# Optimization experiments

Hardware: AMD Instinct MI355X
Metric: run time of the kernel (lower is better)

## Reference

```python
import math
import jax, jax.numpy as jnp
from jax import lax

D_MODEL = 1024
BATCH = 8
SEQ = 2048
DEPTH = 4
DEC_BATCH = 128
DEC_SEQ = 8
PAST_LEN = 16384

N_MIXERS = 3
N_LAYERS_A = (DEPTH + 2) // 3
N_LAYERS_B = (DEPTH + 1) // 3
N_LAYERS_C = DEPTH // 3
D_FF = 4 * D_MODEL
CONV_W = 4
NORM_EPS = 1e-6

D_LRU = D_MODEL
LRU_BLOCKS = 8
LRU_BLOCK = D_LRU // LRU_BLOCKS
LRU_C = 8.0

D_SSM = 2 * D_MODEL
SSM_HEADDIM = 64
SSM_HEADS = D_SSM // SSM_HEADDIM
SSM_GROUPS = 8
SSM_HPG = SSM_HEADS // SSM_GROUPS
SSM_STATE = 128
SSM_CONV_DIM = D_SSM + 2 * SSM_GROUPS * SSM_STATE
SSM_IN = D_SSM + SSM_CONV_DIM + SSM_HEADS
SSM_CHUNK = 128
SSM_NORM_EPS = 1e-5

RWKV_HEAD = 64
RWKV_HEADS = D_MODEL // RWKV_HEAD
D_DECAY_LORA = 64
D_AAA_LORA = 64
D_GATE_LORA = 128
GN_EPS = 64e-5


def rmsnorm(x, w):
    xf = x.astype(jnp.float32)
    y = xf * lax.rsqrt(jnp.mean(xf * xf, axis=-1, keepdims=True) + NORM_EPS)
    return (y * w.astype(jnp.float32)).astype(x.dtype)


def causal_conv(x, buf, w, b):
    L = x.shape[1]
    xp = jnp.concatenate([buf.astype(x.dtype), x], axis=1)
    y = b + xp[:, 0:L] * w[0]
    for k in range(1, CONV_W):
        y = y + xp[:, k:k + L] * w[k]
    return y, xp[:, -(CONV_W - 1):]


def _lin_combine(e1, e2):
    a1, b1 = e1
    a2, b2 = e2
    return a1 * a2, a2 * b1 + b2


def rglru_mixer(u, conv_buf, h0, start_pos, w_in, conv_w, conv_b, w_r, b_r, w_i, b_i, lam, w_out):
    bsz, L, _ = u.shape
    f32 = jnp.float32
    xb, gate = jnp.split(u @ w_in, 2, axis=-1)
    xc, new_buf = causal_conv(xb, conv_buf, conv_w, conv_b)
    xblk = xc.reshape(bsz, L, LRU_BLOCKS, LRU_BLOCK)
    r = jax.nn.sigmoid(jnp.einsum("blhi,hij->blhj", xblk, w_r).reshape(bsz, L, D_LRU) + b_r)
    i = jax.nn.sigmoid(jnp.einsum("blhi,hij->blhj", xblk, w_i).reshape(bsz, L, D_LRU) + b_i)
    log_a = -LRU_C * r.astype(f32) * jax.nn.softplus(-lam.astype(f32))
    reset = ((start_pos + jnp.arange(L)) == 0)[None, :, None]
    a = jnp.where(reset, 0.0, jnp.exp(log_a))
    mult = jnp.where(reset, 1.0, jnp.sqrt(-jnp.expm1(2.0 * log_a)))
    bterm = mult * (i * xc).astype(f32)
    bterm = bterm.at[:, 0].add(a[:, 0] * h0.astype(f32))
    _, h = lax.associative_scan(_lin_combine, (a, bterm), axis=1)
    y = (h * jax.nn.gelu(gate.astype(f32))).astype(u.dtype)
    return y @ w_out, new_buf, h[:, -1].astype(h0.dtype)


def ssd_chunked(x, dt, A, B, C, s0):
    f32 = jnp.float32
    bsz, L = x.shape[:2]
    q = SSM_CHUNK if L % SSM_CHUNK == 0 else L
    nc = L // q
    xc = x.reshape(bsz, nc, q, SSM_GROUPS, SSM_HPG, SSM_HEADDIM).astype(f32)
    dtc = dt.reshape(bsz, nc, q, SSM_GROUPS, SSM_HPG).astype(f32)
    Bc = B.reshape(bsz, nc, q, SSM_GROUPS, SSM_STATE).astype(f32)
    Cc = C.reshape(bsz, nc, q, SSM_GROUPS, SSM_STATE).astype(f32)
    acs = jnp.cumsum(dtc * A, axis=2)
    xdt = xc * dtc[..., None]
    seg = acs[:, :, :, None] - acs[:, :, None, :]
    mask = jnp.tril(jnp.ones((q, q), bool))[:, :, None, None]
    Ldec = jnp.exp(jnp.where(mask, seg, -jnp.inf))
    CB = jnp.einsum("bcign,bcjgn->bcijg", Cc, Bc)
    y_diag = jnp.einsum("bcijg,bcijge,bcjgep->bcigep", CB, Ldec, xdt)
    decay_end = jnp.exp(acs[:, :, -1:] - acs)
    st = jnp.einsum("bcjgn,bcjge,bcjgep->bcgepn", Bc, decay_end, xdt)
    chunk_decay = jnp.exp(acs[:, :, -1])

    def step(s, inp):
        dec, st_c = inp
        return s * dec[..., None, None] + st_c, s

    s_fin, s_start = lax.scan(step, s0.astype(f32),
                              (jnp.moveaxis(chunk_decay, 1, 0), jnp.moveaxis(st, 1, 0)))
    s_start = jnp.moveaxis(s_start, 0, 1)
    y_off = jnp.einsum("bcign,bcige,bcgepn->bcigep", Cc, jnp.exp(acs), s_start)
    y = (y_diag + y_off).reshape(bsz, L, SSM_GROUPS, SSM_HPG, SSM_HEADDIM)
    return y, s_fin


def mamba2_mixer(u, conv_buf, ssm0, w_in, conv_w, conv_b, dt_bias, a_log, d_skip, norm_w, w_out):
    bsz, L, _ = u.shape
    f32 = jnp.float32
    z, xbc, dt = jnp.split(u @ w_in, [D_SSM, D_SSM + SSM_CONV_DIM], axis=-1)
    xbc, new_buf = causal_conv(xbc, conv_buf, conv_w, conv_b)
    xbc = jax.nn.silu(xbc)
    xs, Bm, Cm = jnp.split(xbc, [D_SSM, D_SSM + SSM_GROUPS * SSM_STATE], axis=-1)
    xs = xs.reshape(bsz, L, SSM_GROUPS, SSM_HPG, SSM_HEADDIM)
    Bm = Bm.reshape(bsz, L, SSM_GROUPS, SSM_STATE)
    Cm = Cm.reshape(bsz, L, SSM_GROUPS, SSM_STATE)
    dt = jax.nn.softplus(dt.astype(f32) + dt_bias.astype(f32)).reshape(bsz, L, SSM_GROUPS, SSM_HPG)
    A = -jnp.exp(a_log.astype(f32)).reshape(SSM_GROUPS, SSM_HPG)
    s0 = ssm0.reshape(bsz, SSM_GROUPS, SSM_HPG, SSM_HEADDIM, SSM_STATE)
    y, s_fin = ssd_chunked(xs, dt, A, Bm, Cm, s0)
    y = y + d_skip.astype(f32).reshape(SSM_GROUPS, SSM_HPG, 1) * xs.astype(f32)
    yg = (y.reshape(bsz, L, D_SSM) * jax.nn.silu(z.astype(f32))).reshape(bsz, L, SSM_GROUPS, D_SSM // SSM_GROUPS)
    yg = yg * lax.rsqrt(jnp.mean(yg * yg, axis=-1, keepdims=True) + SSM_NORM_EPS)
    yg = (yg.reshape(bsz, L, D_SSM) * norm_w.astype(f32)).astype(u.dtype)
    s_fin = s_fin.reshape(bsz, SSM_HEADS, SSM_HEADDIM, SSM_STATE).astype(ssm0.dtype)
    return yg @ w_out, new_buf, s_fin


def rwkv7_mixer(u, shift0, wkv0, mu, w_rkv, w0, w_w1, w_w2, a0, w_a1, w_a2, w_g1, w_g2,
                k_k, k_a, r_k, lnx_w, lnx_b, w_out):
    bsz, L, _ = u.shape
    f32 = jnp.float32
    prev = jnp.concatenate([shift0[:, None].astype(u.dtype), u[:, :-1]], axis=1)
    xm = u[None] + (prev - u)[None] * mu[:, None, None, :]
    r, k, v = jnp.einsum("sbld,sde->sble", xm[:3], w_rkv)
    xw, xa, xg = xm[3], xm[4], xm[5]
    w_log = -jax.nn.softplus(-(w0 + jnp.tanh(xw @ w_w1) @ w_w2)) - 0.5
    decay = jnp.exp(-jnp.exp(w_log.astype(f32)))
    a = jax.nn.sigmoid(a0 + (xa @ w_a1) @ w_a2)
    g = jax.nn.sigmoid(xg @ w_g1) @ w_g2

    def heads(t):
        return t.reshape(bsz, L, RWKV_HEADS, RWKV_HEAD).astype(f32)

    kk = heads(k * k_k)
    kk = kk / jnp.maximum(jnp.linalg.norm(kk, axis=-1, keepdims=True), 1e-12)
    k = k * (1.0 + (a - 1.0) * k_a)
    r_h, k_h, v_h, a_h, w_h = heads(r), heads(k), heads(v), heads(a), heads(decay)

    def step(S, inp):
        r_t, k_t, v_t, kk_t, a_t, w_t = inp
        sa = jnp.einsum("bhvk,bhk->bhv", S, kk_t)
        S = (S * w_t[:, :, None, :] - sa[..., None] * (kk_t * a_t)[:, :, None, :]
             + v_t[..., None] * k_t[:, :, None, :])
        return S, jnp.einsum("bhvk,bhk->bhv", S, r_t)

    seq = tuple(jnp.moveaxis(t, 1, 0) for t in (r_h, k_h, v_h, kk, a_h, w_h))
    S_fin, o = lax.scan(step, wkv0.astype(f32), seq)
    o = jnp.moveaxis(o, 0, 1)
    mean = jnp.mean(o, axis=-1, keepdims=True)
    var = jnp.mean(jnp.square(o - mean), axis=-1, keepdims=True)
    o = ((o - mean) * lax.rsqrt(var + GN_EPS)).reshape(bsz, L, D_MODEL) * lnx_w + lnx_b
    bonus = (jnp.sum(r_h * k_h * r_k, axis=-1, keepdims=True) * v_h).reshape(bsz, L, D_MODEL)
    out = ((o + bonus) * g).astype(u.dtype)
    return out @ w_out, u[:, -1], S_fin.astype(wkv0.dtype)


def sqrelu_mlp(u, w1, w2):
    return jnp.square(jax.nn.relu(u @ w1)) @ w2


def run_trunk(x, lru_conv, lru_h, ssm_conv, ssm_state, rw_shift, rw_wkv, start_pos, p):
    n_lc, n_lh, n_sc, n_ss, n_rs, n_rw = [], [], [], [], [], []
    ia = ib = ic = 0
    for layer in range(DEPTH):
        u = rmsnorm(x, p["norm_mix"][layer])
        kind = layer % N_MIXERS
        if kind == 0:
            out, cb, h = rglru_mixer(u, lru_conv[ia], lru_h[ia], start_pos,
                                     p["lru_w_in"][ia], p["lru_conv_w"][ia], p["lru_conv_b"][ia],
                                     p["lru_w_r"][ia], p["lru_b_r"][ia], p["lru_w_i"][ia], p["lru_b_i"][ia],
                                     p["lru_lambda"][ia], p["lru_w_out"][ia])
            n_lc.append(cb)
            n_lh.append(h)
            ia += 1
        elif kind == 1:
            out, cb, s = mamba2_mixer(u, ssm_conv[ib], ssm_state[ib],
                                      p["ssm_w_in"][ib], p["ssm_conv_w"][ib], p["ssm_conv_b"][ib],
                                      p["ssm_dt_bias"][ib], p["ssm_a_log"][ib], p["ssm_d"][ib],
                                      p["ssm_norm_w"][ib], p["ssm_w_out"][ib])
            n_sc.append(cb)
            n_ss.append(s)
            ib += 1
        else:
            out, sh, S = rwkv7_mixer(u, rw_shift[ic], rw_wkv[ic],
                                     p["rwkv_mu"][ic], p["rwkv_w_rkv"][ic], p["rwkv_w0"][ic],
                                     p["rwkv_w_w1"][ic], p["rwkv_w_w2"][ic], p["rwkv_a0"][ic],
                                     p["rwkv_w_a1"][ic], p["rwkv_w_a2"][ic], p["rwkv_w_g1"][ic],
                                     p["rwkv_w_g2"][ic], p["rwkv_k_k"][ic], p["rwkv_k_a"][ic],
                                     p["rwkv_r_k"][ic], p["rwkv_lnx_w"][ic], p["rwkv_lnx_b"][ic],
                                     p["rwkv_w_out"][ic])
            n_rs.append(sh)
            n_rw.append(S)
            ic += 1
        x = x + out.astype(x.dtype)
        x = x + sqrelu_mlp(rmsnorm(x, p["norm_ffn"][layer]), p["ffn_w1"][layer], p["ffn_w2"][layer]).astype(x.dtype)
# ... rest of the reference not shown
```

## Files before the change

### kernel.hip

```cpp
#include <hip/hip_runtime.h>
#include <hip/hip_cooperative_groups.h>
#include <stdint.h>
#include <stdio.h>
#include <string.h>
namespace cg = cooperative_groups;

typedef unsigned short bf16_t;
typedef __attribute__((ext_vector_type(8))) short bf16x8;
typedef __attribute__((ext_vector_type(16))) float f32x16;

#define DI __device__ __forceinline__

constexpr int T_ = 17408;
constexpr int TP_ = 16384;
constexpr int NTHR = 256;
constexpr int MT_ = T_ / 128;

enum {
  I_XP = 0, I_XS, I_ST_LC, I_ST_LH, I_ST_SC, I_ST_SS, I_ST_RS, I_ST_RW,
  I_NMIX, I_NFFN, I_NFIN,
  I_LRU_WIN, I_LRU_CW, I_LRU_CB, I_LRU_WR, I_LRU_BR, I_LRU_WI, I_LRU_BI, I_LRU_LAM, I_LRU_WOUT,
  I_SSM_WIN, I_SSM_CW, I_SSM_CB, I_SSM_DTB, I_SSM_ALOG, I_SSM_D, I_SSM_NW, I_SSM_WOUT,
  I_RW_MU, I_RW_WRKV, I_RW_W0, I_RW_WW1, I_RW_WW2, I_RW_A0, I_RW_WA1, I_RW_WA2, I_RW_WG1, I_RW_WG2,
  I_RW_KK, I_RW_KA, I_RW_RK, I_RW_LNW, I_RW_LNB, I_RW_WOUT,
// ... 298 lines not shown
  const bf16_t* A2p = MIX ? (j.A2 + (size_t)(m0 + lrow) * j.lda + kc * 8 + (size_t)kt0 * 64) : nullptr;
  const bf16_t* Bp = j.Bt + (size_t)(n0 + lrow) * j.ldb + kc * 8 + (size_t)kt0 * 64;
  const size_t astep = (size_t)32 * j.lda, bstep = (size_t)32 * j.ldb;
  const bool bv0 = (n0 + lrow) < j.nvalid, bv1 = (n0 + lrow + 32) < j.nvalid;
  const bool bv2 = (n0 + lrow + 64) < j.nvalid, bv3 = (n0 + lrow + 96) < j.nvalid;
  const uint4 z4 = make_uint4(0, 0, 0, 0);

#define LD1(s, i, kt)                                                                 \
  qa##s##i = *(const uint4*)(Ap + i * astep + (kt) * 64);                             \
  if (MIX) qc##s##i = *(const uint4*)(A2p + i * astep + (kt) * 64);                   \
  qb##s##i = z4;                                                                      \
  if (bv##i) qb##s##i = *(const uint4*)(Bp + i * bstep + (kt) * 64);
#define GLOAD(s, kt) { LD1(s, 0, kt) LD1(s, 1, kt) LD1(s, 2, kt) LD1(s, 3, kt) }
#define ST1(s, i, As_, Bs_)                                                           \
  if (MIX) {                                                                          \
    float f1[8], f2[8]; unpack8(qa##s##i, f1); unpack8(qc##s##i, f2);                 \
    _Pragma("unroll") for (int e = 0; e < 8; ++e) f1[e] = f1[e] + (f2[e] - f1[e]) * mu8[e]; \
    qa##s##i = pack8(f1);                                                             \
  }                                                                                   \
  *(uint4*)(As_ + (lrow + 32 * i) * 144 + kc * 16) = qa##s##i;                        \
  *(uint4*)(Bs_ + (lrow + 32 * i) * 144 + kc * 16) = qb##s##i;
#define SSTORE(s, kt, buf)                                                            \
  {                                                                                   \
    char* As_ = smem + (buf) * 36864; char* Bs_ = As_ + 18432;                        \
    float mu8[8];                                                                     \
    if (MIX) load8f(j.mu + (kt0 + (kt)) * 64 + kc * 8, mu8);                          \
    ST1(s, 0, As_, Bs_) ST1(s, 1, As_, Bs_) ST1(s, 2, As_, Bs_) ST1(s, 3, As_, Bs_)   \
  }
#define LOADF(F, ks)                                                                  \
  bf16x8 F##a0 = *(const bf16x8*)(ap + (ks) * 32);                                    \
  bf16x8 F##a1 = *(const bf16x8*)(ap + 32 * 144 + (ks) * 32);                         \
  bf16x8 F##b0 = *(const bf16x8*)(bp + (ks) * 32);                                    \
  bf16x8 F##b1 = *(const bf16x8*)(bp + 32 * 144 + (ks) * 32);
#define MFMA4(F)                                                                      \
  acc[0][0] = mfma32(F##a0, F##b0, acc[0][0]);                                        \
  acc[0][1] = mfma32(F##a0, F##b1, acc[0][1]);                                        \
  acc[1][0] = mfma32(F##a1, F##b0, acc[1][0]);                                        \
  acc[1][1] = mfma32(F##a1, F##b1, acc[1][1]);
#define COMPUTE(buf)                                                                  \
  {                                                                                   \
    const char* As_ = smem + (buf) * 36864; const char* Bs_ = As_ + 18432;            \
    const char* ap = As_ + (wm * 64 + r32) * 144 + hh * 16;                           \
    const char* bp = Bs_ + (wn * 64 + r32) * 144 + hh * 16;                           \
    LOADF(f0, 0) LOADF(f1, 1)                                                         \
    __builtin_amdgcn_sched_barrier(0);                                                \
    MFMA4(f0)                                                                         \
    LOADF(f2, 2)                                                                      \
    __builtin_amdgcn_sched_barrier(0);                                                \
    MFMA4(f1)                                                                         \
    LOADF(f3, 3)                                                                      \
    __builtin_amdgcn_sched_barrier(0);                                                \
    MFMA4(f2)                                                                         \
    __builtin_amdgcn_sched_barrier(0);                                                \
    MFMA4(f3)                                                                         \
    __builtin_amdgcn_sched_barrier(0);                                                \
  }

  qa10 = qa11 = qa12 = qa13 = qb10 = qb11 = qb12 = qb13 = z4;
  if (MIX) {
    GLOAD(0, 0);
    SSTORE(0, 0, 0);
    __syncthreads();
    for (int i = 0; i < nk; ++i) {
      if (i + 1 < nk) GLOAD(0, i + 1);
      if (i & 1) { COMPUTE(1); } else { COMPUTE(0); }
      if (i + 1 < nk) { if (i & 1) { SSTORE(0, i + 1, 0); } else { SSTORE(0, i + 1, 1); } }
      __syncthreads();
    }
  } else if (nk == 1) {
    GLOAD(0, 0);
    SSTORE(0, 0, 0);
    __syncthreads();
    COMPUTE(0);
    __syncthreads();
  } else {
    GLOAD(0, 0);
    GLOAD(1, 1);
    SSTORE(0, 0, 0);
    __syncthreads();
#pragma unroll 1
    for (int i = 0; i + 2 < nk; i += 2) {
      GLOAD(0, i + 2);
      COMPUTE(0);
      SSTORE(1, i + 1, 1);
      __syncthreads();
      GLOAD(1, i + 3);
      COMPUTE(1);
      SSTORE(0, i + 2, 0);
      __syncthreads();
    }
    COMPUTE(0);
    SSTORE(1, nk - 1, 1);
    __syncthreads();
    COMPUTE(1);
    __syncthreads();
  }
#undef LD1
#undef ST1
#undef LOADF
#undef MFMA4
#undef GLOAD
#undef SSTORE
#undef COMPUTE

  if (EPI == EPI_GATES) {
    const int ch = (n0 >> 7) * 64 + wn * 32 + r32;
    const float br = j.x0[ch], bi = j.x1[ch];
    const float spl = softplusf_(-j.x2[ch]);
    const bf16_t* XC = (const bf16_t*)j.o1;
    float* AA = (float*)j.o0;
    float* BBp = AA + (size_t)T_ * 1024;
#pragma unroll
    for (int mi = 0; mi < 2; ++mi)
#pragma unroll
      for (int r = 0; r < 16; ++r) {
        const int row = m0 + wm * 64 + mi * 32 + (r & 3) + 8 * (r >> 2) + 4 * hh;
        const float rg = sigmoidf_(acc[mi][0][r] + br);
        const float ig = sigmoidf_(acc[mi][1][r] + bi);
        const float la = -8.f * rg * spl;
        const float xc = bf2f(XC[(size_t)row * 1024 + ch]);
        const bool reset = (row < TP_) && ((row & 2047) == 0);
        const float a = reset ? 0.f : __expf(la);
        const float mult = reset ? 1.f : sqrtf(fmaxf(-expm1f(2.f * la), 0.f));
        AA[(size_t)row * 1024 + ch] = a;
        BBp[(size_t)row * 1024 + ch] = mult * ig * xc;
      }
  } else {
#pragma unroll
    for (int mi = 0; mi < 2; ++mi)
#pragma unroll
      for (int ni = 0; ni < 2; ++ni)
#pragma unroll
        for (int r = 0; r < 16; ++r) {
          const int row = m0 + wm * 64 + mi * 32 + (r & 3) + 8 * (r >> 2) + 4 * hh;
          const int col = n0 + wn * 64 + ni * 32 + r32;
          epi_elem<EPI>(j, row, col, acc[mi][ni][r]);
          if ((r & 7) == 7) __builtin_amdgcn_sched_barrier(0);
        }
  }
}

constexpr int DSLOT = 24576;
template <int EPI>
DI void gemm_tile_dma(const GJob& j, int m0, int n0, int k0, int k1, char* smem, unsigned* wflag = nullptr, unsigned epoch = 0u) {
  const int tid = TIDX, lane = tid & 63, w = tid >> 6;
  const int wm = w >> 1, wn = w & 1, r32 = lane & 31, hh = lane >> 5;
  f32x16 acc[2][4];
#pragma unroll
  for (int a = 0; a < 2; ++a)
#pragma unroll
    for (int b = 0; b < 4; ++b)
#pragma unroll
      for (int r = 0; r < 16; ++r) acc[a][b][r] = 0.f;
  const int nk = k1 - k0;
  const int dr = lane >> 2;
  const int dc = (lane & 3) ^ ((lane >> 4) & 3);
  const int nlim = j.nvalid - 1;
  const size_t kofs = (size_t)k0 * 32 + dc * 8;
  const bf16_t* gA0 = j.A + (size_t)(m0 + 32 * w + dr) * j.lda + kofs;
  const bf16_t* gA1 = j.A + (size_t)(m0 + 32 * w + 16 + dr) * j.lda + kofs;
  const bf16_t* gB0 = j.Bt + (size_t)min(n0 + 64 * w + dr, nlim) * j.ldb + kofs;
  const bf16_t* gB1 = j.Bt + (size_t)min(n0 + 64 * w + 16 + dr, nlim) * j.ldb + kofs;
  const bf16_t* gB2 = j.Bt + (size_t)min(n0 + 64 * w + 32 + dr, nlim) * j.ldb + kofs;
  const bf16_t* gB3 = j.Bt + (size_t)min(n0 + 64 * w + 48 + dr, nlim) * j.ldb + kofs;
  char* ldsA = smem + (2 * w) * 1024 + lane * 16;
  char* ldsB = smem + 8192 + (4 * w) * 1024 + lane * 16;
  const unsigned lbase = (unsigned)(unsigned long long)(LAS char*)smem;
  const int fsw = (r32 >> 2) & 3;
  const unsigned pa = (unsigned)((wm * 64 + r32) * 64), pb = (unsigned)(8192 + (wn * 128 + r32) * 64);
  const unsigned po0 = (unsigned)(((hh) ^ fsw) * 16), po1 = (unsigned)(((2 + hh) ^ fsw) * 16);

#define DMA1(gp, lp) __builtin_amdgcn_global_load_lds((const unsigned*)(gp), (unsigned*)(lp), 16, 0, 0)
#define ISSUE(kt, slot)                                                                          \
  {                                                                                              \
    const int ko_ = (kt) * 32;                                                                   \
    char* la_ = ldsA + (slot) * DSLOT; char* lb_ = ldsB + (slot) * DSLOT;                        \
    DMA1(gA0 + ko_, la_); DMA1(gA1 + ko_, la_ + 1024);                                           \
    DMA1(gB0 + ko_, lb_); DMA1(gB1 + ko_, lb_ + 1024); DMA1(gB2 + ko_, lb_ + 2048); DMA1(gB3 + ko_, lb_ + 3072); \
  }
#define SB_ __builtin_amdgcn_sched_barrier(0)

  asm volatile("s_waitcnt vmcnt(0)" ::: "memory");
  const int last = nk - 1;
  ISSUE(0, 0);
  { const int t1 = min(1, last); ISSUE(t1, 1); }
  int sl_r = 0, sl_w = 2;
#pragma unroll 1
  for (int i = 0; i < nk; ++i) {
    asm volatile("s_waitcnt vmcnt(6)" ::: "memory");
    __builtin_amdgcn_s_barrier();
    const int ko2 = min(i + 2, last) * 32;
    char* la2 = ldsA + sl_w * DSLOT; char* lb2 = ldsB + sl_w * DSLOT;
    const unsigned sl = lbase + (unsigned)(sl_r * DSLOT);
    sl_r = (sl_r == 2) ? 0 : sl_r + 1;
    sl_w = (sl_w == 2) ? 0 : sl_w + 1;
    bf16x8 a00, a10, a01, a11, b00, b10, b20, b30, b01, b11, b21, b31;
    const unsigned aA0 = sl + pa + po0, aB0 = sl + pb + po0, aA1 = sl + pa + po1, aB1 = sl + pb + po1;
    asm volatile("ds_read_b128 %0, %1" : "=v"(a00) : "v"(aA0));
    asm volatile("ds_read_b128 %0, %1 offset:2048" : "=v"(a10) : "v"(aA0));
    asm volatile("ds_read_b128 %0, %1" : "=v"(b00) : "v"(aB0));
    asm volatile("ds_read_b128 %0, %1 offset:2048" : "=v"(b10) : "v"(aB0));
    asm volatile("ds_read_b128 %0, %1 offset:4096" : "=v"(b20) : "v"(aB0));
    asm volatile("ds_read_b128 %0, %1 offset:6144" : "=v"(b30) : "v"(aB0));
    asm volatile("ds_read_b128 %0, %1" : "=v"(a01) : "v"(aA1));
    asm volatile("ds_read_b128 %0, %1 offset:2048" : "=v"(a11) : "v"(aA1));
    asm volatile("ds_read_b128 %0, %1" : "=v"(b01) : "v"(aB1));
    asm volatile("ds_read_b128 %0, %1 offset:2048" : "=v"(b11) : "v"(aB1));
    asm volatile("ds_read_b128 %0, %1 offset:4096" : "=v"(b21) : "v"(aB1));
    asm volatile("ds_read_b128 %0, %1 offset:6144" : "=v"(b31) : "v"(aB1));
    DMA1(gA0 + ko2, la2);
    asm volatile("s_waitcnt lgkmcnt(0)" : "+v"(a00), "+v"(a10), "+v"(b00), "+v"(b10), "+v"(b20), "+v"(b30),
                 "+v"(a01), "+v"(a11), "+v"(b01), "+v"(b11), "+v"(b21), "+v"(b31) :: "memory");
    acc[0][0] = mfma32(a00, b00, acc[0][0]);
    acc[0][1] = mfma32(a00, b10, acc[0][1]);
    acc[0][2] = mfma32(a00, b20, acc[0][2]);
    SB_; DMA1(gA1 + ko2, la2 + 1024); SB_;
    acc[0][3] = mfma32(a00, b30, acc[0][3]);
    acc[1][0] = mfma32(a10, b00, acc[1][0]);
    acc[1][1] = mfma32(a10, b10, acc[1][1]);
    SB_; DMA1(gB0 + ko2, lb2); SB_;
    acc[1][2] = mfma32(a10, b20, acc[1][2]);
    acc[1][3] = mfma32(a10, b30, acc[1][3]);
    acc[0][0] = mfma32(a01, b01, acc[0][0]);
    SB_; DMA1(gB1 + ko2, lb2 + 1024); SB_;
    acc[0][1] = mfma32(a01, b11, acc[0][1]);
    acc[0][2] = mfma32(a01, b21, acc[0][2]);
    acc[0][3] = mfma32(a01, b31, acc[0][3]);
    SB_; DMA1(gB2 + ko2, lb2 + 2048); SB_;
    acc[1][0] = mfma32(a11, b01, acc[1][0]);
    acc[1][1] = mfma32(a11, b11, acc[1][1]);
    acc[1][2] = mfma32(a11, b21, acc[1][2]);
    SB_; DMA1(gB3 + ko2, lb2 + 3072); SB_;
    acc[1][3] = mfma32(a11, b31, acc[1][3]);
  }
  asm volatile("s_waitcnt vmcnt(0)" ::: "memory");
  __builtin_amdgcn_s_barrier();
#undef ISSUE
#undef DMA1
#undef SB_
  if (wflag) {
    if (threadIdx.x == 0) {
      unsigned sp = 0;
      while (xb_ld(wflag) != epoch) { __builtin_amdgcn_s_sleep(1); if (++sp > (1u << 24)) break; }
      __builtin_amdgcn_fence(__ATOMIC_ACQUIRE, "agent");
      asm volatile("s_waitcnt vmcnt(0)" ::: "memory");
    }
    __syncthreads();
  }

  if (EPI == EPI_GATES) {
    const bf16_t* XC = (const bf16_t*)j.o1;
    float* AA = (float*)j.o0;
    float* BBp = AA + (size_t)T_ * 1024;
#pragma unroll
    for (int g = 0; g < 2; ++g) {
      const int ch = (n0 >> 8) * 128 + wn * 64 + g * 32 + r32;
      const float br = j.x0[ch], bi = j.x1[ch];
      const float spl = softplusf_(-j.x2[ch]);
#pragma unroll
      for (int mi = 0; mi < 2; ++mi)
#pragma unroll
        for (int r = 0; r < 16; ++r) {
          const int row = m0 + wm * 64 + mi * 32 + (r & 3) + 8 * (r >> 2) + 4 * hh;
          const float rg = sigmoidf_(acc[mi][2 * g][r] + br);
          const float ig = sigmoidf_(acc[mi][2 * g + 1][r] + bi);
          const float la = -8.f * rg * spl;
          const float xc = bf2f(XC[(size_t)row * 1024 + ch]);
          const bool reset = (row < TP_) && ((row & 2047) == 0);
          const float a = reset ? 0.f : __expf(la);
          const float mult = reset ? 1.f : sqrtf(fmaxf(-expm1f(2.f * la), 0.f));
          AA[(size_t)row * 1024 + ch] = a;
          BBp[(size_t)row * 1024 + ch] = mult * ig * xc;
        }
    }
  } else {
    const int lq = lane & 3;
#pragma unroll
    for (int mi = 0; mi < 2; ++mi)
#pragma unroll
      for (int ni = 0; ni < 4; ++ni)
#pragma unroll
        for (int g4 = 0; g4 < 4; ++g4) {
          float v[4] = {acc[mi][ni][4 * g4], acc[mi][ni][4 * g4 + 1], acc[mi][ni][4 * g4 + 2], acc[mi][ni][4 * g4 + 3]};
          quad_transpose4(v, lq);
          const int row = m0 + wm * 64 + mi * 32 + 8 * g4 + 4 * hh + lq;
          const int col = n0 + wn * 128 + ni * 32 + (r32 & ~3);
          epi4<EPI>(j, row, col, v);
        }
    if (EPI == EPI_SSM_XBC) {
      if (n0 + wn * 128 == 4096) {
        const float dtb = j.x0[r32];
#pragma unroll
        for (int mi = 0; mi < 2; ++mi)
#pragma unroll
          for (int r = 0; r < 16; ++r) {
            const int row = m0 + wm * 64 + mi * 32 + (r & 3) + 8 * (r >> 2) + 4 * hh;
            ((float*)j.o1)[(size_t)row * 32 + r32] = softplusf_(acc[mi][0][r] + dtb);
          }
      }
    }
  }
}

#define VBLOCK() ((int)(((volatile LAS unsigned*)&xb_words)[3]))
DI void tile_map(int L, int ntn, int& mt, int& nt) {
  const int gw = ((ntn & 7) == 0) ? 8 : (((ntn & 3) == 0) ? 4 : 0);
  if (gw) {
    const int gs = 8 * gw, grp = L / gs, loc = L - grp * gs, gpr = ntn / gw;
    const int gm = grp / gpr, gn = grp - gm * gpr;
    mt = gm * 8 + loc / gw; nt = gn * gw + (loc - (loc / gw) * gw);
  } else { mt = L / ntn; nt = L - mt * ntn; }
}

template <int EPI, bool MIX>
DI void gemm_run(const GJob& j, int ntn, int& toff, char* smem, int vb_) {
  const int G = gridDim.x;
  const int ntiles = MT_ * ntn;
  const int start = (int)((vb_ - (toff % G) + G) % G);
  const int nk = j.K >> 6;
  for (int tile = start; tile < ntiles; tile += G) {
    int mt, nt; tile_map(tile, ntn, mt, nt);
    if (MIX) gemm_tile<EPI, MIX>(j, mt * 128, nt * 128, 0, nk, smem);
    else gemm_tile_dma<EPI>(j, mt * 128, nt * 256, 0, nk * 2, smem);
  }
  toff += ntiles;
}

template <int EPI>
DI void gemm_streamk(const GJob& j, int ntn, char* smem, int vb_, unsigned* flags, unsigned epoch) {
  const int G = gridDim.x;
  const int nk = j.K >> 5;
  const int total = MT_ * ntn * nk;
  int per = (total + G - 1) / G;
  if (per < nk) per = nk;
  int s0 = vb_ * per;
  const int s1 = min(s0 + per, total);
  while (s0 < s1) {
    const int tile = s0 / nk, k0 = s0 - tile * nk;
    const int k1 = min(nk, k0 + (s1 - s0));
    int mt, nt; tile_map(tile, ntn, mt, nt);
    unsigned* wf = (k0 == 0 && k1 < nk) ? (flags + tile) : nullptr;
    gemm_tile_dma<EPI>(j, mt * 128, nt * 256, k0, k1, smem, wf, epoch);
    if (k0 > 0) {
      asm volatile("s_waitcnt vmcnt(0)" ::: "memory");
      __syncthreads();
      if (threadIdx.x == 0) {
        __builtin_amdgcn_fence(__ATOMIC_RELEASE, "agent");
        asm volatile("s_waitcnt vmcnt(0)" ::: "memory");
        __hip_atomic_store(flags + tile, epoch, __ATOMIC_RELAXED, __HIP_MEMORY_SCOPE_AGENT);
      }
    }
    s0 += k1 - k0;
  }
}

template <int EPI, int SPLIT, int NKC>
DI void gemm_splitk(const GJob& j, int ntn, char* smem, int vb_) {
  const int G = gridDim.x;
  const int nitems = MT_ * ntn * SPLIT;
  for (int it = vb_; it < nitems; it += G) {
    const int tile = it / SPLIT, sp = it - tile * SPLIT;
    int mt, nt; tile_map(tile, ntn, mt, nt);
    gemm_tile<EPI, false>(j, mt * 128, nt * 128, sp * NKC, sp * NKC + NKC, smem);
  }
}

DI GJob mkjob(const bf16_t* A, int lda, const bf16_t* Bt, int ldb, int K, int nvalid) {
  GJob j;
  j.A = A; j.A2 = nullptr; j.mu = nullptr; j.Bt = Bt; j.lda = lda; j.ldb = ldb; j.K = K; j.nvalid = nvalid;
  j.o0 = nullptr; j.o1 = nullptr; j.x0 = nullptr; j.x1 = nullptr; j.x2 = nullptr; j.ldo = 0; j.act = 0;
  return j;
}

struct TJob { const float* src; bf16_t* dst; int K, N, src_ld, kind, n_off; };

DI TJob get_tjob(const Params& p, int j) {
  bf16_t* wt = (bf16_t*)(p.ws + W_WT);
  TJob o; o.kind = 0; o.n_off = 0;
  if (j < 36) {
    const int ia = j / 18, r = j % 18;
    if (r == 0) { o.src = p.in[I_LRU_WIN] + (size_t)ia * 1024 * 2048; o.dst = wt + WA_IN + (size_t)ia * 2048 * 1024; o.K = 1024; o.N = 2048; o.src_ld = 2048; }
    else if (r == 1) { o.src = p.in[I_LRU_WOUT] + (size_t)ia * 1024 * 1024; o.dst = wt + WA_OUT + (size_t)ia * 1024 * 1024; o.K = 1024; o.N = 1024; o.src_ld = 1024; }
    else {
      const int isI = (r >= 10) ? 1 : 0; const int h = (r - 2) & 7;
      o.src = p.in[isI ? I_LRU_WI : I_LRU_WR] + ((size_t)ia * 8 + h) * 128 * 128;
      o.dst = wt + WA_G + (size_t)ia * 2048 * 128; o.K = 128; o.N = 128; o.src_ld = 128; o.kind = 1 + isI; o.n_off = h * 128;
    }
  } else if (j == 36) { o.src = p.in[I_SSM_WIN] + 2048; o.dst = wt + WB_XBC; o.K = 1024; o.N = 4128; o.src_ld = 6176; }
  else if (j == 37) { o.src = p.in[I_SSM_WIN]; o.dst = wt + WB_Z; o.K = 1024; o.N = 2048; o.src_ld = 6176; }
  else if (j == 38) { o.src = p.in[I_SSM_WOUT]; o.dst = wt + WB_OUT; o.K = 2048; o.N = 1024; o.src_ld = 1024; }
  else if (j < 42) { const int s = j - 39; o.src = p.in[I_RW_WRKV] + (size_t)s * 1024 * 1024; o.dst = wt + WC_RKV + (size_t)s * 1024 * 1024; o.K = 1024; o.N = 1024; o.src_ld = 1024; }
  else if (j == 42) { o.src = p.in[I_RW_WW1]; o.dst = wt + WC_L1; o.K = 1024; o.N = 64; o.src_ld = 64; }
  else if (j == 43) { o.src = p.in[I_RW_WA1]; o.dst = wt + WC_L1 + 64 * 1024; o.K = 1024; o.N = 64; o.src_ld = 64; }
  else if (j == 44) { o.src = p.in[I_RW_WG1]; o.dst = wt + WC_L1 + 128 * 1024; o.K = 1024; o.N = 128; o.src_ld = 128; }
  else if (j == 45) { o.src = p.in[I_RW_WW2]; o.dst = wt + WC_W2; o.K = 64; o.N = 1024; o.src_ld = 1024; }
  else if (j == 46) { o.src = p.in[I_RW_WA2]; o.dst = wt + WC_A2; o.K = 64; o.N = 1024; o.src_ld = 1024; }
  else if (j == 47) { o.src = p.in[I_RW_WG2]; o.dst = wt + WC_G2; o.K = 128; o.N = 1024; o.src_ld = 1024; }
  else if (j == 48) { o.src = p.in[I_RW_WOUT]; o.dst = wt + WC_OUT; o.K = 1024; o.N = 1024; o.src_ld = 1024; }
  else {
    const int l = (j - 49) >> 1, which = (j - 49) & 1;
    if (!which) { o.src = p.in[I_FFN_W1] + (size_t)l * 1024 * 4096; o.dst = wt + WF_1 + (size_t)l * 4096 * 1024; o.K = 1024; o.N = 4096; o.src_ld = 4096; }
    else { o.src = p.in[I_FFN_W2] + (size_t)l * 4096 * 1024; o.dst = wt + WF_2 + (size_t)l * 4096 * 1024; o.K = 4096; o.N = 1024; o.src_ld = 1024; }
  }
  return o;
}
constexpr int N_TJOBS = 57;

DI void ph_prologue(const Params& p, char* smem) {
  const int tid = TIDX, G = gridDim.x;
  {
    const float4* xp = (const float4*)p.in[I_XP];
    const float4* xs = (const float4*)p.in[I_XS];
    float4* X = (float4*)(p.ws + W_X);
    const size_t np = (size_t)TP_ * 256, nt = (size_t)T_ * 256;
    for (size_t i = (size_t)blockIdx.x * NTHR + tid; i < nt; i += (size_t)G * NTHR)
      X[i] = (i < np) ? xp[i] : xs[i - np];
  }
  float* tile = (float*)smem;
  int toff = 0;
  for (int jn = 0; jn < N_TJOBS; ++jn) {
    const TJob tj = get_tjob(p, jn);
    const int nkt = tj.K >> 6, nnt = (tj.N + 63) >> 6;
    const int ntiles = nkt * nnt;
    const int start = (((int)blockIdx.x - (toff % G)) + G) % G;
    for (int t = start; t < ntiles; t += G) {
      const int kt = t / nnt, nt = t - kt * nnt;
      const int k0 = kt * 64, n0 = nt * 64;
      __syncthreads();
#pragma unroll 4
      for (int i = 0; i < 16; ++i) {
        const int k = i * 4 + (tid >> 6), n = tid & 63;
        float v = 0.f;
        if (n0 + n < tj.N) v = tj.src[(size_t)(k0 + k) * tj.src_ld + n0 + n];
        tile[k * 65 + n] = v;
      }
      __syncthreads();
      const int n = tid >> 2, kq = tid & 3;
      if (n0 + n < tj.N) {
        int nrow = n0 + n;
        if (tj.kind) {
          const int ch = tj.n_off + n0 + n;
          nrow = (ch >> 6) * 128 + ((ch >> 5) & 1) * 64 + (tj.kind - 1) * 32 + (ch & 31);
        }
        float f[8], g[8];
#pragma unroll
        for (int e = 0; e < 8; ++e) { f[e] = tile[(kq * 16 + e) * 65 + n]; g[e] = tile[(kq * 16 + 8 + e) * 65 + n]; }
        uint4* d = (uint4*)(tj.dst + (size_t)nrow * tj.K + k0 + kq * 16);
        d[0] = pack8(f); d[1] = pack8(g);
      }
    }
    toff += ntiles;
  }
}

DI void ph_rmsnorm(const Params& p, int mode, const float* w) {
  const int tid_ = TIDX; const int lane = tid_ & 63;
  const int gw = blockIdx.x * 4 + (tid_ >> 6), nw = gridDim.x * 4;
  const float* X = (const float*)(p.ws + W_X);
  bf16_t* U = (bf16_t*)(p.ws + W_U);
  bf16_t* UP = (bf16_t*)(p.ws + SC_UP);
  float4 wv[4];
#pragma unroll
  for (int i = 0; i < 4; ++i) wv[i] = ((const float4*)w)[lane + 64 * i];
  for (int row = gw; row < T_; row += nw) {
    const float4* xr = (const float4*)(X + (size_t)row * 1024);
    float4 v[4]; float ss = 0.f;
#pragma unroll
    for (int i = 0; i < 4; ++i) { v[i] = xr[lane + 64 * i]; ss += v[i].x * v[i].x + v[i].y * v[i].y + v[i].z * v[i].z + v[i].w * v[i].w; }
    ss = wave_sum(ss);
    const float rstd = rsqrtf(ss * (1.f / 1024.f) + 1e-6f);
    int seq, l, L; tok_info(row, seq, l, L);
#pragma unroll
    for (int i = 0; i < 4; ++i) {
      const int c = 4 * (lane + 64 * i);
      float4 y = make_float4(v[i].x * rstd * wv[i].x, v[i].y * rstd * wv[i].y, v[i].z * rstd * wv[i].z, v[i].w * rstd * wv[i].w);
      if (mode == 2) {
        *(float4*)(p.out + O_Y + (size_t)row * 1024 + c) = y;
      } else {
        uint2 pk = make_uint2(pack2(y.x, y.y), pack2(y.z, y.w));
        *(uint2*)(U + (size_t)row * 1024 + c) = pk;
        if (mode == 1) {
          if (l + 1 < L) *(uint2*)(UP + (size_t)(row + 1) * 1024 + c) = pk;
          if (l == 0) {
            uint2 pz = make_uint2(0, 0);
            if (seq >= 8) { float4 s = *(const float4*)(p.in[I_ST_RS] + (size_t)(seq - 8) * 1024 + c); pz = make_uint2(pack2(s.x, s.y), pack2(s.z, s.w)); }
            *(uint2*)(UP + (size_t)row * 1024 + c) = pz;
          }
          if (l == L - 1) {
            float* o = (seq < 8) ? (p.out + O_RS_P + (size_t)seq * 1024 + c) : (p.out + O_RS_S + (size_t)(seq - 8) * 1024 + c);
            *(float4*)o = y;
          }
        }
      }
    }
  }
}

template <int C, bool SILU>
DI void ph_conv(const bf16_t* __restrict__ src, bf16_t* __restrict__ dst, const float* __restrict__ cw,
                const float* __restrict__ cb, const float* __restrict__ state,
                float* __restrict__ out_p, float* __restrict__ out_s) {
  constexpr int GR = C / 8;
  const size_t total = (size_t)T_ * GR;
#pragma unroll 2
  for (size_t idx = (size_t)blockIdx.x * NTHR + TIDX; idx < total; idx += (size_t)gridDim.x * NTHR) {
    const int t = (int)(idx / GR), c = (int)(idx % GR) * 8;
    int seq, l, L; tok_info(t, seq, l, L);
    float acc[8]; load8f(cb + c, acc);
    float xcur[8];
#pragma unroll
    for (int jj = 0; jj < 4; ++jj) {
      const int ls = l - 3 + jj;
      float xv[8];
      if (ls >= 0) { unpack8(*(const uint4*)(src + (size_t)(t - 3 + jj) * C + c), xv); }
      else if (seq >= 8) { load8f(state + ((size_t)(seq - 8) * 3 + (ls + 3)) * C + c, xv); }
      else {
#pragma unroll
        for (int e = 0; e < 8; ++e) xv[e] = 0.f;
      }
      float w8[8]; load8f(cw + (size_t)jj * C + c, w8);
#pragma unroll
      for (int e = 0; e < 8; ++e) acc[e] += w8[e] * xv[e];
      if (jj == 3) {
#pragma unroll
        for (int e = 0; e < 8; ++e) xcur[e] = xv[e];
      }
    }
    if (SILU) {
#pragma unroll
      for (int e = 0; e < 8; ++e) acc[e] = siluf_(acc[e]);
    }
    *(uint4*)(dst + (size_t)t * C + c) = pack8(acc);
    if (l >= L - 3) {
      const int r = l - (L - 3);
      float* o = (seq < 8) ? (out_p + ((size_t)seq * 3 + r) * C + c) : (out_s + ((size_t)(seq - 8) * 3 + r) * C + c);
      store8f(o, xcur);
    }
  }
}

DI void ph_lru_scan1(const Params& p) {
  const float* AA = (const float*)(p.ws + SA_AA);
  const float* BB = (const float*)(p.ws + SA_BB);
  float* CP = (float*)(p.ws + SA_CP);
  float* CS = (float*)(p.ws + SA_CS);
  const int total = 8 * 64 * 1024;
  for (int idx = blockIdx.x * NTHR + TIDX; idx < total; idx += gridDim.x * NTHR) {
    const int ch = idx & 1023, c = (idx >> 10) & 63, b = idx >> 16;
    const size_t base = ((size_t)b * 2048 + c * 32) * 1024 + ch;
    float P = 1.f, S = 0.f;
    float av[32], bv[32];
#pragma unroll
    for (int s = 0; s < 32; ++s) { av[s] = AA[base + (size_t)s * 1024]; bv[s] = BB[base + (size_t)s * 1024]; }
#pragma unroll
    for (int s = 0; s < 32; ++s) { S = av[s] * S + bv[s]; P *= av[s]; }
    CP[idx] = P; CS[idx] = S;
  }
}
DI void ph_lru_scan2(const Params& p, int ia) {
  const float* AA = (const float*)(p.ws + SA_AA);
  const float* BB = (const float*)(p.ws + SA_BB);
  const float* CP = (const float*)(p.ws + SA_CP);
  const float* CS = (const float*)(p.ws + SA_CS);
  bf16_t* GT = (bf16_t*)(p.ws + SA_GT);
  const int nP = 8 * 64 * 1024, total = nP + 128 * 1024;
  for (int idx = blockIdx.x * NTHR + TIDX; idx < total; idx += gridDim.x * NTHR) {
    if (idx < nP) {
      const int ch = idx & 1023, c = (idx >> 10) & 63, b = idx >> 16;
      const size_t base = ((size_t)b * 2048 + c * 32) * 1024 + ch;
      float av[32], bv[32]; bf16_t gv[32];
#pragma unroll
      for (int s = 0; s < 32; ++s) { const size_t o = base + (size_t)s * 1024; av[s] = AA[o]; bv[s] = BB[o]; gv[s] = GT[o]; }
      float h = 0.f;
#pragma unroll 8
      for (int c2 = 0; c2 < c; ++c2) {
        const int ci = ((b * 64 + c2) << 10) + ch;
        h = CP[ci] * h + CS[ci];
      }
#pragma unroll
      for (int s = 0; s < 32; ++s) {
        const size_t o = base + (size_t)s * 1024;
        h = av[s] * h + bv[s];
        GT[o] = f2bf(h * bf2f(gv[s]));
      }
      if (c == 63) p.out[O_LH_P + ((size_t)ia * 8 + b) * 1024 + ch] = h;
    } else {
      const int u = idx - nP; const int ch = u & 1023, s = u >> 10;
      float h = p.in[I_ST_LH][((size_t)ia * 128 + s) * 1024 + ch];
      const size_t base = ((size_t)TP_ + s * 8) * 1024 + ch;
#pragma unroll
      for (int q = 0; q < 8; ++q) {
        const size_t o = base + (size_t)q * 1024;
        h = AA[o] * h + BB[o];
        GT[o] = f2bf(h * bf2f(GT[o]));
      }
      p.out[O_LH_S + ((size_t)ia * 128 + s) * 1024 + ch] = h;
    }
  }
}

DI void ssd_item(const Params& p, char* smem, int seq, int h) {
  const int tid = TIDX, lane = tid & 63, w = tid >> 6, r32 = lane & 31, hh = lane >> 5;
  bf16_t* Cs = (bf16_t*)smem;
  bf16_t* Bs = Cs + 64 * 136;
  bf16_t* Sb = Bs + 64 * 136;
  bf16_t* Xt = Sb + 64 * 136;
  bf16_t* Btr = Xt + 64 * 72;
  float* dts = (float*)(Btr + 128 * 72);
  float* acs = dts + 64;
  bf16_t* Ws = Bs;
  const bf16_t* XBC = (const bf16_t*)(p.ws + SB_XBC);
  const float* DT = (const float*)(p.ws + SB_DT);
  bf16_t* Y = (bf16_t*)(p.ws + SB_Y);
  const bool prompt = seq < 8;
  const int nchunk = prompt ? 32 : 1, Lv = prompt ? 64 : 8;
  const int tbase = prompt ? seq * 2048 : TP_ + (seq - 8) * 8;
  const int g = h >> 2;
  const float Ah = -__expf(p.in[I_SSM_ALOG][h]);
  const float Dh = p.in[I_SSM_D][h];
  f32x16 accS[2];
  {
    const float* s0 = p.in[I_ST_SS] + ((size_t)(seq - 8) * 32 + h) * 64 * 128;
#pragma unroll
    for (int mi = 0; mi < 2; ++mi)
#pragma unroll
      for (int r = 0; r < 16; ++r) {
        const int prow = mi * 32 + (r & 3) + 8 * (r >> 2) + 4 * hh, n = 32 * w + r32;
        accS[mi][r] = prompt ? 0.f : s0[(size_t)prow * 128 + n];
// ... 560 lines not shown
```

Before: 6.175 ms.

## Use half-height 64-row tiles for the decode rows in DMA GEMM path

```diff
diff --git a/kernel.hip b/kernel.hip
--- a/kernel.hip
+++ b/kernel.hip
@@ -624,6 +624,101 @@
   }
 }
 
+template <int EPI>
+DI void gemm_tile_dma_h(const GJob& j, int m0, int n0, int nk, char* smem) {
+  const int tid = TIDX, lane = tid & 63, w = tid >> 6;
+  const int wm = w >> 1, wn = w & 1, r32 = lane & 31, hh = lane >> 5;
+  f32x16 acc[4];
+#pragma unroll
+  for (int b = 0; b < 4; ++b)
+#pragma unroll
+    for (int r = 0; r < 16; ++r) acc[b][r] = 0.f;
+  const int dr = lane >> 2;
+  const int dc = (lane & 3) ^ ((lane >> 4) & 3);
+  const int nlim = j.nvalid - 1;
+  const size_t kofs = (size_t)dc * 8;
+  const bf16_t* gA0 = j.A + (size_t)(m0 + 16 * w + dr) * j.lda + kofs;
+  const bf16_t* gB0 = j.Bt + (size_t)min(n0 + 64 * w + dr, nlim) * j.ldb + kofs;
+  const bf16_t* gB1 = j.Bt + (size_t)min(n0 + 64 * w + 16 + dr, nlim) * j.ldb + kofs;
+  const bf16_t* gB2 = j.Bt + (size_t)min(n0 + 64 * w + 32 + dr, nlim) * j.ldb + kofs;
+  const bf16_t* gB3 = j.Bt + (size_t)min(n0 + 64 * w + 48 + dr, nlim) * j.ldb + kofs;
+  char* ldsA = smem + w * 1024 + lane * 16;
+  char* ldsB = smem + 8192 + (4 * w) * 1024 + lane * 16;
+  const unsigned lbase = (unsigned)(unsigned long long)(LAS char*)smem;
+  const int fsw = (r32 >> 2) & 3;
+  const unsigned pa = (unsigned)((wm * 32 + r32) * 64), pb = (unsigned)(8192 + (wn * 128 + r32) * 64);
+  const unsigned po0 = (unsigned)(((hh) ^ fsw) * 16), po1 = (unsigned)(((2 + hh) ^ fsw) * 16);
+#define DMA1(gp, lp) __builtin_amdgcn_global_load_lds((const unsigned*)(gp), (unsigned*)(lp), 16, 0, 0)
+#define ISSUEH(kt, slot)                                                                         \
+  {                                                                                              \
+    const int ko_ = (kt) * 32;                                                                   \
+    char* la_ = ldsA + (slot) * DSLOT; char* lb_ = ldsB + (slot) * DSLOT;                        \
+    DMA1(gA0 + ko_, la_);                                                                        \
+    DMA1(gB0 + ko_, lb_); DMA1(gB1 + ko_, lb_ + 1024); DMA1(gB2 + ko_, lb_ + 2048); DMA1(gB3 + ko_, lb_ + 3072); \
+  }
+  asm volatile("s_waitcnt vmcnt(0)" ::: "memory");
+  const int last = nk - 1;
+  ISSUEH(0, 0);
+  { const int t1 = min(1, last); ISSUEH(t1, 1); }
+  int sl_r = 0, sl_w = 2;
+#pragma unroll 1
+  for (int i = 0; i < nk; ++i) {
+    asm volatile("s_waitcnt vmcnt(5)" ::: "memory");
+    __builtin_amdgcn_s_barrier();
+    { const int t2 = min(i + 2, last); ISSUEH(t2, sl_w); }
+    const unsigned sl = lbase + (unsigned)(sl_r * DSLOT);
+    sl_r = (sl_r == 2) ? 0 : sl_r + 1;
+    sl_w = (sl_w == 2) ? 0 : sl_w + 1;
+    bf16x8 a00, a01, b00, b10, b20, b30, b01, b11, b21, b31;
+    const unsigned aA0 = sl + pa + po0, aB0 = sl + pb + po0, aA1 = sl + pa + po1, aB1 = sl + pb + po1;
+    asm volatile("ds_read_b128 %0, %1" : "=v"(a00) : "v"(aA0));
+    asm volatile("ds_read_b128 %0, %1" : "=v"(b00) : "v"(aB0));
+    asm volatile("ds_read_b128 %0, %1 offset:2048" : "=v"(b10) : "v"(aB0));
+    asm volatile("ds_read_b128 %0, %1 offset:4096" : "=v"(b20) : "v"(aB0));
+    asm volatile("ds_read_b128 %0, %1 offset:6144" : "=v"(b30) : "v"(aB0));
+    asm volatile("ds_read_b128 %0, %1" : "=v"(a01) : "v"(aA1));
+    asm volatile("ds_read_b128 %0, %1" : "=v"(b01) : "v"(aB1));
+    asm volatile("ds_read_b128 %0, %1 offset:2048" : "=v"(b11) : "v"(aB1));
+    asm volatile("ds_read_b128 %0, %1 offset:4096" : "=v"(b21) : "v"(aB1));
+    asm volatile("ds_read_b128 %0, %1 offset:6144" : "=v"(b31) : "v"(aB1));
+    asm volatile("s_waitcnt lgkmcnt(0)" : "+v"(a00), "+v"(b00), "+v"(b10), "+v"(b20), "+v"(b30),
+                 "+v"(a01), "+v"(b01), "+v"(b11), "+v"(b21), "+v"(b31) :: "memory");
+    acc[0] = mfma32(a00, b00, acc[0]);
+    acc[1] = mfma32(a00, b10, acc[1]);
+    acc[2] = mfma32(a00, b20, acc[2]);
+    acc[3] = mfma32(a00, b30, acc[3]);
+    acc[0] = mfma32(a01, b01, acc[0]);
+    acc[1] = mfma32(a01, b11, acc[1]);
+    acc[2] = mfma32(a01, b21, acc[2]);
+    acc[3] = mfma32(a01, b31, acc[3]);
+  }
+  asm volatile("s_waitcnt vmcnt(0)" ::: "memory");
+  __builtin_amdgcn_s_barrier();
+#undef ISSUEH
+#undef DMA1
+  const int lq = lane & 3;
+#pragma unroll
+  for (int ni = 0; ni < 4; ++ni)
+#pragma unroll
+    for (int g4 = 0; g4 < 4; ++g4) {
+      float v[4] = {acc[ni][4 * g4], acc[ni][4 * g4 + 1], acc[ni][4 * g4 + 2], acc[ni][4 * g4 + 3]};
+      quad_transpose4(v, lq);
+      const int row = m0 + wm * 32 + 8 * g4 + 4 * hh + lq;
+      const int col = n0 + wn * 128 + ni * 32 + (r32 & ~3);
+      epi4<EPI>(j, row, col, v);
+    }
+  if (EPI == EPI_SSM_XBC) {
+    if (n0 + wn * 128 == 4096) {
+      const float dtb = j.x0[r32];
+#pragma unroll
+      for (int r = 0; r < 16; ++r) {
+        const int row = m0 + wm * 32 + (r & 3) + 8 * (r >> 2) + 4 * hh;
+        ((float*)j.o1)[(size_t)row * 32 + r32] = softplusf_(acc[0][r] + dtb);
+      }
+    }
+  }
+}
+
 #define VBLOCK() ((int)(((volatile LAS unsigned*)&xb_words)[3]))
 DI void tile_map(int L, int ntn, int& mt, int& nt) {
   const int gw = ((ntn & 7) == 0) ? 8 : (((ntn & 3) == 0) ? 4 : 0);
@@ -637,15 +732,29 @@
 template <int EPI, bool MIX>
 DI void gemm_run(const GJob& j, int ntn, int& toff, char* smem, int vb_) {
   const int G = gridDim.x;
-  const int ntiles = MT_ * ntn;
-  const int start = (int)((vb_ - (toff % G) + G) % G);
   const int nk = j.K >> 6;
-  for (int tile = start; tile < ntiles; tile += G) {
-    int mt, nt; tile_map(tile, ntn, mt, nt);
-    if (MIX) gemm_tile<EPI, MIX>(j, mt * 128, nt * 128, 0, nk, smem);
-    else gemm_tile_dma<EPI>(j, mt * 128, nt * 256, 0, nk * 2, smem);
-  }
-  toff += ntiles;
+  if (MIX) {
+    const int ntiles = MT_ * ntn;
+    const int start = (int)((vb_ - (toff % G) + G) % G);
+    for (int tile = start; tile < ntiles; tile += G) {
+      int mt, nt; tile_map(tile, ntn, mt, nt);
+      gemm_tile<EPI, MIX>(j, mt * 128, nt * 128, 0, nk, smem);
+    }
+    toff += ntiles;
+  } else {
+    const int nfull = 128 * ntn, nhalf = 16 * ntn, ntot = nfull + nhalf;
+    const int start = (int)((vb_ - (toff % G) + G) % G);
+    for (int item = start; item < ntot; item += G) {
+      if (item < nfull) {
+        int mt, nt; tile_map(item, ntn, mt, nt);
+        gemm_tile_dma<EPI>(j, mt * 128, nt * 256, 0, nk * 2, smem);
+      } else {
+        const int h = item - nfull, hm = h / ntn, nt = h - hm * ntn;
+        gemm_tile_dma_h<EPI>(j, TP_ + hm * 64, nt * 256, nk * 2, smem);
+      }
+    }
+    toff += ntot;
+  }
 }
 
 template <int EPI>
```

Result: no change. 6.108 ms (-1.1%).
